# Kernel tuning notes

Hardware: AMD Instinct MI355X
Metric: run time of the kernel (lower is better)

The kernel has to match this reference:

```python
"""Hybrid autoregressive decoder trunk (DEPTH layers).

Each layer (pre-RMSNorm before every sub-layer, plain residual adds):
  1. h += 1/2 * SwiGLU_1(norm(h))                        (macaron first half-step)
  2. h += W_out [ S5-SSM group | Diff-attention group ]   (parallel head groups reading one
     normalised input through ONE combined input projection; outputs concatenated)
  3. h += CrossAttn(norm(h), norm(mem))                   (4 heads into 256 memory tokens)
  4. h += 1/2 * SwiGLU_2(norm(h))                        (macaron second half-step)
final RMSNorm.

Inputs: x (BATCH, SEQ, D_MODEL), mem (BATCH, MEM_LEN, D_MODEL), per-layer parameters stacked
along a leading DEPTH axis, one T5 relative-bias table (NUM_BUCKETS, DIFF_HEADS) shared by all layers.
Output: (BATCH, SEQ, D_MODEL).
"""
import math
import jax, jax.numpy as jnp
from jax import lax


D_MODEL = 1024
BATCH = 4
SEQ = 8192
DEPTH = 2

MEM_LEN = 256
SSM_WIDTH = D_MODEL // 2
SSM_GROUP = 16
SSM_GROUPS = SSM_WIDTH // SSM_GROUP
SSM_STATE = 64
DIFF_WIDTH = D_MODEL - SSM_WIDTH
DIFF_HEADS = 4
DIFF_V_DIM = DIFF_WIDTH // DIFF_HEADS
DIFF_QK_DIM = DIFF_V_DIM // 2
MIX_WIDTH = SSM_WIDTH + DIFF_WIDTH
IN_PROJ_WIDTH = SSM_WIDTH + 3 * DIFF_WIDTH
XATTN_HEADS = 4
XATTN_HEAD_DIM = D_MODEL // XATTN_HEADS
D_FF = ((8 * D_MODEL // 3 + 127) // 128) * 128
NUM_BUCKETS = 32
MAX_DISTANCE = 128
Q_BLOCK = 128
EPS = 1e-6


def rms_norm(x, gain):
    x32 = x.astype(jnp.float32)
    y = x32 * lax.rsqrt(jnp.mean(x32 * x32, axis=-1, keepdims=True) + EPS)
    return (y * gain.astype(jnp.float32)).astype(x.dtype)


def swiglu(x, w_gate, w_up, w_down):
    return (jax.nn.silu(x @ w_gate) * (x @ w_up)) @ w_down


def rel_bucket(rel):
    """T5 unidirectional bucket of distance rel = q_pos - k_pos (negative -> bucket 0, masked later)."""
    n = jnp.maximum(rel, 0)
    max_exact = NUM_BUCKETS // 2
    n_f = jnp.maximum(n, 1).astype(jnp.float32)
    large = max_exact + (jnp.log(n_f / max_exact) / math.log(MAX_DISTANCE / max_exact)
                         * (NUM_BUCKETS - max_exact)).astype(jnp.int32)
    large = jnp.minimum(large, NUM_BUCKETS - 1)
    return jnp.where(n < max_exact, n, large)


def s5_scan(u, lam_re, lam_im, b_re, b_im, c_re, c_im, d, log_dt):
    """u: (B, L, G, H) real. Complex diagonal state (G, P) per group, ZOH discretisation.
    Returns Re(C state) + D * u, shape (B, L, G, H), float32."""
    f32 = jnp.float32
    u32 = u.astype(f32)
    lam = lax.complex(jnp.minimum(lam_re.astype(f32), -1e-4), lam_im.astype(f32))
    dt = jnp.exp(log_dt.astype(f32))[:, None]
    lam_bar = jnp.exp(lam * dt)
    b = lax.complex(b_re.astype(f32), b_im.astype(f32))
    b_bar = ((lam_bar - 1.0) / lam)[:, :, None] * b
    bu = jnp.einsum('gph,blgh->blgp', b_bar, u32.astype(jnp.complex64))
    a = jnp.broadcast_to(lam_bar, (1, u.shape[1]) + lam_bar.shape)

    def combine(e_i, e_j):
        a_i, b_i = e_i
        a_j, b_j = e_j
        return a_j * a_i, a_j * b_i + b_j

    _, states = lax.associative_scan(combine, (a, bu), axis=1)
    c = lax.complex(c_re.astype(f32), c_im.astype(f32))
    return jnp.real(jnp.einsum('ghp,blgp->blgh', c, states)) + d.astype(f32) * u32


def diff_attention(q, k, v, lam, rel_bias):
    """Causal differential attention swept over 128-query blocks.
    q, k: (B, L, H, 2, dqk); v: (B, L, H, dv); lam scalar; rel_bias (NUM_BUCKETS, H)."""
    f32 = jnp.float32
    B, L = q.shape[0], q.shape[1]
    nb = L // Q_BLOCK
    scale = DIFF_QK_DIM ** -0.5
    k32 = k.astype(f32)
    v32 = v.astype(f32)
    q_blocks = q.astype(f32).reshape(B, nb, Q_BLOCK, DIFF_HEADS, 2, DIFF_QK_DIM).transpose(1, 0, 2, 3, 4, 5)
    starts = jnp.arange(nb, dtype=jnp.int32) * Q_BLOCK
    k_pos = jnp.arange(L, dtype=jnp.int32)
    table = rel_bias.astype(f32)

    def block(args):
        qb, start = args
        rel = (start + jnp.arange(Q_BLOCK, dtype=jnp.int32))[:, None] - k_pos[None, :]
        bias = table[rel_bucket(rel)].transpose(2, 0, 1)
        s = jnp.einsum('bqhmd,bkhmd->bhmqk', qb, k32) * scale + bias[None, :, None]
        s = jnp.where(rel >= 0, s, -jnp.inf)
        p = jax.nn.softmax(s, axis=-1)
        a = p[:, :, 0] - lam * p[:, :, 1]
        return jnp.einsum('bhqk,bkhe->bqhe', a, v32)

    out = lax.map(block, (q_blocks, starts))
    return out.transpose(1, 0, 2, 3, 4).reshape(B, L, DIFF_HEADS, DIFF_V_DIM)


def hybrid_mixer(u, w_in, lam_re, lam_im, b_re, b_im, c_re, c_im, d, log_dt, w_glu, b_glu,
                 ssm_out_norm, lq1, lk1, lq2, lk2, subln, w_out, rel_bias, lam_init):
    f32 = jnp.float32
    B, L, _ = u.shape
    z = u @ w_in
    o0 = SSM_WIDTH
    ssm_in = z[..., :o0].reshape(B, L, SSM_GROUPS, SSM_GROUP)
    q = z[..., o0:o0 + DIFF_WIDTH].reshape(B, L, DIFF_HEADS, 2, DIFF_QK_DIM)
    k = z[..., o0 + DIFF_WIDTH:o0 + 2 * DIFF_WIDTH].reshape(B, L, DIFF_HEADS, 2, DIFF_QK_DIM)
    v = z[..., o0 + 2 * DIFF_WIDTH:].reshape(B, L, DIFF_HEADS, DIFF_V_DIM)

    y = s5_scan(ssm_in, lam_re, lam_im, b_re, b_im, c_re, c_im, d, log_dt).reshape(B, L, SSM_WIDTH)
    y = jax.nn.gelu(y).astype(u.dtype) @ w_glu + b_glu
    y_val, y_gate = jnp.split(y, 2, axis=-1)
    y_ssm = rms_norm(y_val * jax.nn.sigmoid(y_gate), ssm_out_norm)

    lam = (jnp.exp(jnp.sum(lq1.astype(f32) * lk1.astype(f32)))
           - jnp.exp(jnp.sum(lq2.astype(f32) * lk2.astype(f32))) + lam_init)
    o = diff_attention(q, k, v, lam, rel_bias)
    o = rms_norm(o, subln) * (1.0 - lam_init)
    y_attn = o.reshape(B, L, DIFF_WIDTH).astype(u.dtype)

    return jnp.concatenate([y_ssm.astype(u.dtype), y_attn], axis=-1) @ w_out


def memory_cross_attention(hq, m, wq, wkv, wo):
    f32 = jnp.float32
    B, L, _ = hq.shape
    q = (hq @ wq).reshape(B, L, XATTN_HEADS, XATTN_HEAD_DIM)
    kv = (m @ wkv).reshape(B, m.shape[1], 2, XATTN_HEADS, XATTN_HEAD_DIM)
    s = jnp.einsum('bqhd,bkhd->bhqk', q.astype(f32), kv[:, :, 0].astype(f32)) * XATTN_HEAD_DIM ** -0.5
    p = jax.nn.softmax(s, axis=-1)
    o = jnp.einsum('bhqk,bkhd->bqhd', p, kv[:, :, 1].astype(f32)).astype(hq.dtype)
    return o.reshape(B, L, D_MODEL) @ wo


def setup_inputs(seed: int = 0) -> dict:
    key = jax.random.key(seed)
    ks = jax.random.split(key, 40)
    f32 = jnp.float32

    def nrm(k, shape, scale):
        return jax.random.normal(k, shape, f32) * scale

    def gain(k, shape):
        return 1.0 + 0.01 * jax.random.normal(k, shape, f32)

    Lr, D, F, G, P, H = DEPTH, D_MODEL, D_FF, SSM_GROUPS, SSM_STATE, SSM_GROUP
    lam_im0 = jnp.broadcast_to(math.pi * jnp.arange(P, dtype=f32), (Lr, G, P))
    return {
        "x": nrm(ks[0], (BATCH, SEQ, D), 1.0),
        "mem": nrm(ks[1], (BATCH, MEM_LEN, D), 1.0),
        "rel_bias": nrm(ks[2], (NUM_BUCKETS, DIFF_HEADS), 0.5),
        "ffn1_norm": gain(ks[3], (Lr, D)),
        "ffn1_w_gate": nrm(ks[4], (Lr, D, F), D ** -0.5),
        "ffn1_w_up": nrm(ks[5], (Lr, D, F), D ** -0.5),
        "ffn1_w_down": nrm(ks[6], (Lr, F, D), F ** -0.5),
        "mix_norm": gain(ks[7], (Lr, D)),
        "w_in": nrm(ks[8], (Lr, D, IN_PROJ_WIDTH), D ** -0.5),
        "ssm_lambda_re": -0.5 + 0.01 * jax.random.normal(ks[9], (Lr, G, P), f32),
        "ssm_lambda_im": lam_im0 + 0.01 * jax.random.normal(ks[10], (Lr, G, P), f32),
        "ssm_b_re": nrm(ks[11], (Lr, G, P, H), (2.0 * H) ** -0.5),
        "ssm_b_im": nrm(ks[12], (Lr, G, P, H), (2.0 * H) ** -0.5),
        "ssm_c_re": nrm(ks[13], (Lr, G, H, P), (2.0 * P) ** -0.5),
        "ssm_c_im": nrm(ks[14], (Lr, G, H, P), (2.0 * P) ** -0.5),
        "ssm_d": nrm(ks[15], (Lr, G, H), 1.0),
        "ssm_log_dt": jax.random.uniform(ks[16], (Lr, G), f32, math.log(1e-3), math.log(1e-1)),
        "ssm_w_glu": nrm(ks[17], (Lr, SSM_WIDTH, 2 * SSM_WIDTH), SSM_WIDTH ** -0.5),
        "ssm_b_glu": nrm(ks[18], (Lr, 2 * SSM_WIDTH), 0.01),
        "ssm_out_norm": gain(ks[19], (Lr, SSM_WIDTH)),
        "diff_lambda_q1": nrm(ks[20], (Lr, DIFF_QK_DIM), 0.1),
        "diff_lambda_k1": nrm(ks[21], (Lr, DIFF_QK_DIM), 0.1),
        "diff_lambda_q2": nrm(ks[22], (Lr, DIFF_QK_DIM), 0.1),
        "diff_lambda_k2": nrm(ks[23], (Lr, DIFF_QK_DIM), 0.1),
        "diff_subln": gain(ks[24], (Lr, DIFF_V_DIM)),
        "w_out": nrm(ks[25], (Lr, MIX_WIDTH, D), MIX_WIDTH ** -0.5),
        "xattn_norm": gain(ks[26], (Lr, D)),
        "mem_norm": gain(ks[27], (Lr, D)),
        "xattn_wq": nrm(ks[28], (Lr, D, D), D ** -0.5),
        "xattn_wkv": nrm(ks[29], (Lr, D, 2 * D), D ** -0.5),
        "xattn_wo": nrm(ks[30], (Lr, D, D), D ** -0.5),
        "ffn2_norm": gain(ks[31], (Lr, D)),
        "ffn2_w_gate": nrm(ks[32], (Lr, D, F), D ** -0.5),
        "ffn2_w_up": nrm(ks[33], (Lr, D, F), D ** -0.5),
        "ffn2_w_down": nrm(ks[34], (Lr, F, D), F ** -0.5),
        "final_norm": gain(ks[35], (D,)),
    }


def reference(x, mem, rel_bias, ffn1_norm, ffn1_w_gate, ffn1_w_up, ffn1_w_down, mix_norm, w_in,
              ssm_lambda_re, ssm_lambda_im, ssm_b_re, ssm_b_im, ssm_c_re, ssm_c_im, ssm_d,
              ssm_log_dt, ssm_w_glu, ssm_b_glu, ssm_out_norm, diff_lambda_q1, diff_lambda_k1,
              diff_lambda_q2, diff_lambda_k2, diff_subln, w_out, xattn_norm, mem_norm, xattn_wq,
              xattn_wkv, xattn_wo, ffn2_norm, ffn2_w_gate, ffn2_w_up, ffn2_w_down, final_norm):
    h = x
    for l in range(DEPTH):
        lam_init = 0.8 - 0.6 * math.exp(-0.3 * l)
        h = h + 0.5 * swiglu(rms_norm(h, ffn1_norm[l]), ffn1_w_gate[l], ffn1_w_up[l], ffn1_w_down[l])
        h = h + hybrid_mixer(rms_norm(h, mix_norm[l]), w_in[l], ssm_lambda_re[l], ssm_lambda_im[l],
                             ssm_b_re[l], ssm_b_im[l], ssm_c_re[l], ssm_c_im[l], ssm_d[l],
                             ssm_log_dt[l], ssm_w_glu[l], ssm_b_glu[l], ssm_out_norm[l],
                             diff_lambda_q1[l], diff_lambda_k1[l], diff_lambda_q2[l],
                             diff_lambda_k2[l], diff_subln[l], w_out[l], rel_bias, lam_init)
        h = h + memory_cross_attention(rms_norm(h, xattn_norm[l]), rms_norm(mem, mem_norm[l]),
                                       xattn_wq[l], xattn_wkv[l], xattn_wo[l])
        h = h + 0.5 * swiglu(rms_norm(h, ffn2_norm[l]), ffn2_w_gate[l], ffn2_w_up[l], ffn2_w_down[l])
    return rms_norm(h, final_norm)
```

## Files before the change

kernel.hip:

```cpp
#include <hip/hip_runtime.h>
#include <hip/hip_cooperative_groups.h>
#include <cstdio>
#include <cstdint>
namespace cg = cooperative_groups;

#define LAS __attribute__((address_space(3)))
typedef unsigned short bf16_t;
typedef short bf16x8 __attribute__((ext_vector_type(8)));
typedef float f32x4 __attribute__((ext_vector_type(4)));
typedef float f32x2 __attribute__((ext_vector_type(2)));
typedef unsigned u32x4 __attribute__((ext_vector_type(4)));
typedef unsigned u32x2 __attribute__((ext_vector_type(2)));
typedef __bf16 bf16x2_t __attribute__((ext_vector_type(2)));

#ifndef PROBE
#define PROBE 0
#endif
#ifndef DEBUG_CHECK
#define DEBUG_CHECK 0
#endif

constexpr int D = 1024, BATCH = 4, SEQ = 8192, T = BATCH * SEQ, DEPTH = 2, MEM = 256, FF = 2816;
constexpr int SSMW = 512, NG = 32, NP = 64, CH = 32  , NCH = SEQ / CH  , UPW = 640  ;
constexpr float EPS = 1e-6f, LOG2E = 1.4426950408889634f;

constexpr size_t MiB = 1u << 20;
constexpr size_t WS_CTL = 0;
constexpr size_t WS_SS = 1 * MiB;
constexpr size_t WS_SSM_SS = WS_SS + 9 * (size_t)T * 4;
constexpr size_t WS_SMALL = 3 * MiB;
constexpr size_t WS_MEMN = 4 * MiB;
constexpr size_t WS_KX = 8 * MiB;
constexpr size_t WS_VXT = 12 * MiB;
constexpr size_t WS_W = 16 * MiB, W_LAYER = 76 * MiB;
constexpr size_t W_GU1 = 0, W_D1 = 11 * MiB, W_GU2 = 16 * MiB + MiB / 2, W_D2 = 27 * MiB + MiB / 2, W_IN = 33 * MiB, W_GLU = 37 * MiB, W_OUT = 38 * MiB,
                 W_Q = 40 * MiB, W_KV = 42 * MiB, W_O = 46 * MiB, W_BM = 48 * MiB, W_MT = 56 * MiB;
constexpr size_t WS_HB = WS_W + 2 * W_LAYER;
constexpr size_t WS_AR = WS_HB + 64 * MiB;
constexpr size_t AR_UP = 0, AR_Q = 40 * MiB, AR_K = 72 * MiB, AR_VT = 104 * MiB, AR_Y = 136 * MiB, AR_MIX = 168 * MiB;
constexpr size_t AR_QX = 0, AR_P = 64 * MiB, AR_OX = 128 * MiB, AR_HID = 0;
constexpr size_t WS_END = WS_AR + 234 * MiB;

constexpr int LDS_BYTES = 147456;
constexpr int LDS_RED = 131072; constexpr int LDS_XB = 131072 + 8192;

struct Args { const float* in[36]; float* out; unsigned char* ws; };
typedef const __attribute__((address_space(4))) Args* KArgsP;
#define KARGS() ({ KArgsP _p = (KArgsP)__builtin_amdgcn_kernarg_segment_ptr(); asm volatile("" : "+s"(_p)); _p; })

__device__ __forceinline__ unsigned cvtpk(float lo, float hi) { f32x2 v = {lo, hi}; bf16x2_t b = __builtin_convertvector(v, bf16x2_t); return __builtin_bit_cast(unsigned, b); }
__device__ __forceinline__ float bf2f(bf16_t x) { return __uint_as_float((unsigned)x << 16); }
__device__ __forceinline__ float wave_sum(float v) {
#pragma unroll
    for (int o = 1; o < 64; o <<= 1) v += __shfl_xor(v, o);
    return v;
}
__device__ __forceinline__ float fq_sum(float v) { v += __shfl_xor(v, 16); v += __shfl_xor(v, 32); return v; }
__device__ __forceinline__ float max3f(float a, float b, float c) { float r; asm("v_max3_f32 %0, %1, %2, %3" : "=v"(r) : "v"(a), "v"(b), "v"(c)); return r; }
__device__ __forceinline__ float xl_max(float v) {
    u32x2 r = __builtin_amdgcn_permlane32_swap(__float_as_uint(v), __float_as_uint(v), false, false); v = fmaxf(__uint_as_float(r[0]), __uint_as_float(r[1]));
    r = __builtin_amdgcn_permlane16_swap(__float_as_uint(v), __float_as_uint(v), false, false); return fmaxf(__uint_as_float(r[0]), __uint_as_float(r[1]));
}
__device__ __forceinline__ float fq_max(float v) { v = fmaxf(v, __shfl_xor(v, 16)); v = fmaxf(v, __shfl_xor(v, 32)); return v; }
__device__ __forceinline__ u32x4 pack8(f32x4 a, f32x4 b) { u32x4 w; w.x = cvtpk(a[0], a[1]); w.y = cvtpk(a[2], a[3]); w.z = cvtpk(b[0], b[1]); w.w = cvtpk(b[2], b[3]); return w; }
__device__ __forceinline__ float fast_exp2(float x) { return __builtin_amdgcn_exp2f(x); }
__device__ __forceinline__ float fast_rcp(float x) { return __builtin_amdgcn_rcpf(x); }
__device__ __forceinline__ float sigmoidf_(float x) { return fast_rcp(1.f + fast_exp2(-x * LOG2E)); }


#define XB_TMO      128
#define XB_XCNT(j)  (256  + 64 * (j))
#define XB_XSUB(j)  (1280 + 64 * (j))
#define XB_XGEN(j)  (2304 + 64 * (j))
#define XB_TOP      3328
#define XB_TOPGEN   3392
#define XCD_BAR_WORDS 3456
#define XB_SPIN_CAP (1u << 22)
__device__ __forceinline__ unsigned xb_ld(unsigned* p)              { return __hip_atomic_load(p, __ATOMIC_RELAXED, __HIP_MEMORY_SCOPE_AGENT); }
__device__ __forceinline__ unsigned xb_add(unsigned* p, unsigned v) { return __hip_atomic_fetch_add(p, v, __ATOMIC_RELAXED, __HIP_MEMORY_SCOPE_AGENT); }
__device__ __forceinline__ unsigned xb_xcc_id() { return (unsigned)__builtin_amdgcn_s_getreg((3 << 11) | 20) & 0xFu; }
#define XB_SPIN(cond, bar) do { unsigned _sp = 0; while (cond) { __builtin_amdgcn_s_sleep(1); \
    if ((++_sp & 255u) == 0u) { if (xb_ld(&(bar)[XB_TMO])) break; if (_sp > XB_SPIN_CAP) { atomicAdd(&(bar)[XB_TMO], 1u); break; } } } } while (0)
struct XcdBarrier { unsigned* bar; unsigned x; volatile LAS unsigned* st; };
__device__ __forceinline__ XcdBarrier xcd_barrier_post(unsigned* bar, volatile LAS unsigned* st) {
// ... 184 lines not shown
#undef PG8_BAR
#undef PG8_SCHED
}

typedef f32x4 (&AccRef)[2][2][4][2];

struct EpiFfnUp {
    static constexpr bool AFTER_DRAIN = false;
    bf16_t* H; const float* ss;
    __device__ __forceinline__ void operator()(AccRef acc, const Unit& u, int wr, int wc, int fr, int fq) const {
#pragma unroll
        for (int ai = 0; ai < 2; ++ai)
#pragma unroll
            for (int m = 0; m < 4; ++m) {
                const int row = u.pm * 256 + ai * 128 + wr * 64 + m * 16 + fr;
                const float rs = rsqrtf(ss[row] * (1.f / D) + EPS);
                f32x4 o[2];
#pragma unroll
                for (int n = 0; n < 2; ++n)
#pragma unroll
                    for (int j = 0; j < 4; ++j) { const float g = acc[ai][0][m][n][j] * rs, up = acc[ai][1][m][n][j] * rs; o[n][j] = g * sigmoidf_(g) * up; }
                *(u32x4*)(H + (size_t)row * FF + u.pn * 128 + wc * 32 + 8 * fq) = pack8(o[0], o[1]);
            }
    }
};
struct EpiResid {
    static constexpr bool AFTER_DRAIN = false;
    const float* hin; float* hout; bf16_t* hb; float* ssn; float scale;
    __device__ __forceinline__ void operator()(AccRef acc, const Unit& u, int wr, int wc, int fr, int fq) const {
#pragma unroll
        for (int ai = 0; ai < 2; ++ai)
#pragma unroll
            for (int m = 0; m < 4; ++m) {
                const int row = u.pm * 256 + ai * 128 + wr * 64 + m * 16 + fr; float part = 0.f;
#pragma unroll
                for (int bj = 0; bj < 2; ++bj) {
                    const size_t idx = (size_t)row * D + u.pn * 256 + bj * 128 + wc * 32 + 8 * fq;
                    const f32x4 o0 = *(const f32x4*)(hin + idx), o1 = *(const f32x4*)(hin + idx + 4);
                    const f32x4 v0 = o0 + acc[ai][bj][m][0] * scale, v1 = o1 + acc[ai][bj][m][1] * scale;
                    *(f32x4*)(hout + idx) = v0; *(f32x4*)(hout + idx + 4) = v1;
                    *(u32x4*)(hb + idx) = pack8(v0, v1);
                    part += (v0[0] * v0[0] + v0[1] * v0[1]) + (v0[2] * v0[2] + v0[3] * v0[3]) + (v1[0] * v1[0] + v1[1] * v1[1]) + (v1[2] * v1[2] + v1[3] * v1[3]);
                }
                part = fq_sum(part);
                if (fq == 0) atomicAdd(ssn + row, part);
            }
    }
};
struct EpiWin {
    static constexpr bool AFTER_DRAIN = false;
    unsigned char* arp; const float* ss;
    __device__ __forceinline__ void operator()(AccRef acc, const Unit& u, int wr, int wc, int fr, int fq) const {
        bf16_t* up = (bf16_t*)(arp + AR_UP); bf16_t* qb = (bf16_t*)(arp + AR_Q); bf16_t* kb = (bf16_t*)(arp + AR_K); bf16_t* vt = (bf16_t*)(arp + AR_VT);
        const int sel = u.pn >> 1;
#pragma unroll
        for (int ai = 0; ai < 2; ++ai)
#pragma unroll
            for (int m = 0; m < 4; ++m) {
                const int row = u.pm * 256 + ai * 128 + wr * 64 + m * 16 + fr;
                float rs = rsqrtf(ss[row] * (1.f / D) + EPS);
                if (sel == 1) rs *= 0.125f * LOG2E;
                const int b = row >> 13, t = row & (SEQ - 1);
#pragma unroll
                for (int bj = 0; bj < 2; ++bj) {
                    const int c = (u.pn & 1) * 256 + bj * 128 + wc * 32 + 8 * fq;
                    const f32x4 v0 = acc[ai][bj][m][0] * rs, v1 = acc[ai][bj][m][1] * rs;
                    if (sel == 0) { const int g = c >> 4, hi0 = c & 15;
                        *(u32x4*)(up + ((size_t)((b * NG + g) * NCH + (t >> 5))) * UPW + (t & 31) * 16 + hi0) = pack8(v0, v1);
                    } else if (sel == 1) { *(u32x4*)(qb + (size_t)row * 512 + c) = pack8(v0, v1);
                    } else if (sel == 2) { *(u32x4*)(kb + (size_t)row * 512 + c) = pack8(v0, v1);
                    } else { const int h = c >> 7, dv = c & 127; bf16_t* p = vt + ((size_t)((b * 4 + h) * 128 + dv)) * SEQ + t;
                        const u32x4 w = pack8(v0, v1);
                        p[0] = (bf16_t)(w.x & 0xffff); p[SEQ] = (bf16_t)(w.x >> 16); p[2 * SEQ] = (bf16_t)(w.y & 0xffff); p[3 * SEQ] = (bf16_t)(w.y >> 16);
                        p[4 * SEQ] = (bf16_t)(w.z & 0xffff); p[5 * SEQ] = (bf16_t)(w.z >> 16); p[6 * SEQ] = (bf16_t)(w.w & 0xffff); p[7 * SEQ] = (bf16_t)(w.w >> 16);
                    }
// ... 31 lines not shown
        const f32x4 bv0 = *(const f32x4*)(bglu + c0), bv1 = *(const f32x4*)(bglu + c0 + 4), bg0 = *(const f32x4*)(bglu + 512 + c0), bg1 = *(const f32x4*)(bglu + 512 + c0 + 4);
#pragma unroll
        for (int ai = 0; ai < 2; ++ai)
#pragma unroll
            for (int m = 0; m < 4; ++m) {
                const int row = u.pm * 256 + ai * 128 + wr * 64 + m * 16 + fr;
                f32x4 o0, o1; float part = 0.f;
#pragma unroll
                for (int j = 0; j < 4; ++j) {
                    o0[j] = (acc[ai][0][m][0][j] + bv0[j]) * sigmoidf_(acc[ai][1][m][0][j] + bg0[j]);
                    o1[j] = (acc[ai][0][m][1][j] + bv1[j]) * sigmoidf_(acc[ai][1][m][1][j] + bg1[j]);
                    part += o0[j] * o0[j] + o1[j] * o1[j];
                }
                *(u32x4*)(mix + (size_t)row * D + c0) = pack8(o0, o1);
                part = fq_sum(part);
                if (fq == 0) atomicAdd(ssq + row, part);
            }
    }
};
struct EpiWq {
    static constexpr bool AFTER_DRAIN = false;
    bf16_t* O; const float* ss; float mul;
    __device__ __forceinline__ void operator()(AccRef acc, const Unit& u, int wr, int wc, int fr, int fq) const {
#pragma unroll
        for (int ai = 0; ai < 2; ++ai)
#pragma unroll
            for (int m = 0; m < 4; ++m) {
                const int row = u.pm * 256 + ai * 128 + wr * 64 + m * 16 + fr;
                const float rs = rsqrtf(ss[row] * (1.f / D) + EPS) * mul;
#pragma unroll
                for (int bj = 0; bj < 2; ++bj)
                    *(u32x4*)(O + (size_t)row * D + u.pn * 256 + bj * 128 + wc * 32 + 8 * fq) = pack8(acc[ai][bj][m][0] * rs, acc[ai][bj][m][1] * rs);
            }
    }
};
struct EpiWkv {
    static constexpr bool AFTER_DRAIN = false;
    bf16_t *kx, *vxt;
    __device__ __forceinline__ void operator()(AccRef acc, const Unit& u, int wr, int wc, int fr, int fq) const {
        const size_t lo = (size_t)u.bz * 1024 * 1024;
#pragma unroll
        for (int ai = 0; ai < 2; ++ai)
#pragma unroll
            for (int m = 0; m < 4; ++m) {
// ... 51 lines not shown
                if (fq == 0) red[1024 + rl * 4 + wc] = s;
            }
        asm volatile("s_waitcnt lgkmcnt(0)" ::: "memory"); __builtin_amdgcn_s_barrier(); asm volatile("" ::: "memory");
#pragma unroll
        for (int ai = 0; ai < 2; ++ai)
#pragma unroll
            for (int m = 0; m < 4; ++m) {
                const int rl = ai * 128 + wr * 64 + m * 16 + fr;
                const f32x4 r4 = *(const LAS f32x4*)(red + 1024 + rl * 4);
                const float inv = 1.f / ((r4[0] + r4[1]) + (r4[2] + r4[3]));
                const size_t row = (size_t)b * SEQ + u.pm * 256 + rl;
#pragma unroll
                for (int bj = 0; bj < 2; ++bj)
                    *(u32x4*)(P + row * D + h * 256 + bj * 128 + wc * 32 + 8 * fq) = pack8(acc[ai][bj][m][0] * inv, acc[ai][bj][m][1] * inv);
            }
    }
};
struct EpiPV {
    static constexpr bool AFTER_DRAIN = false;
    bf16_t* O;
    __device__ __forceinline__ void operator()(AccRef acc, const Unit& u, int wr, int wc, int fr, int fq) const {
        const int b = u.bz >> 2, h = u.bz & 3;
#pragma unroll
        for (int ai = 0; ai < 2; ++ai)
#pragma unroll
            for (int m = 0; m < 4; ++m) {
                const size_t row = (size_t)b * SEQ + u.pm * 256 + ai * 128 + wr * 64 + m * 16 + fr;
#pragma unroll
                for (int bj = 0; bj < 2; ++bj)
                    *(u32x4*)(O + row * D + h * 256 + bj * 128 + wc * 32 + 8 * fq) = pack8(acc[ai][bj][m][0], acc[ai][bj][m][1]);
// ... 98 lines not shown
        if (n < 128) { const int p = n >> 1, ri = n & 1, s = k0 >> 4, hi0 = k0 & 15; const f32x2 lm = lamtab[(CH - 1 - s) * 64 + p];
#pragma unroll
            for (int j = 0; j < 8; ++j) { const f32x2 b = bb[p * 16 + hi0 + j]; v[j] = ri ? (lm[0] * b[1] + lm[1] * b[0]) : (lm[0] * b[0] - lm[1] * b[1]); }
        } else {
#pragma unroll
            for (int j = 0; j < 8; ++j) v[j] = 0.f; }
        u32x4 o; o.x = cvtpk(v[0], v[1]); o.y = cvtpk(v[2], v[3]); o.z = cvtpk(v[4], v[5]); o.w = cvtpk(v[6], v[7]);
        *(u32x4*)(Bm + (size_t)n * 512 + k0) = o; }
    __syncthreads();
}

__device__ __forceinline__ void prologue(KArgsP a, LAS unsigned char* lds, int G) {
    unsigned char* ws = a->ws;
    int tid = threadIdx.x; asm volatile("" : "+v"(tid));
    const int lane = tid & 63, wave = tid >> 6, bid = blockIdx.x;
    { float* z = (float*)(ws + WS_SS) + T; const size_t n = (size_t)10 * T;
      for (size_t i = (size_t)bid * 512 + tid; i < n; i += (size_t)G * 512) z[i] = 0.f; }
    for (int it = bid; it < DEPTH * NG; it += G) { const int l = it >> 5, g = it & 31;
        ssm_matrices(a, l, g, lds, (bf16_t*)(ws + WS_W + l * W_LAYER + W_BM) + (size_t)g * 256 * 512, (bf16_t*)(ws + WS_W + l * W_LAYER + W_MT) + (size_t)g * 512 * UPW); }
    if (bid == 0) {
        float* sm = (float*)(ws + WS_SMALL);
        if (tid < 128) { const int l = tid >> 6, i = tid & 63;
            const float d1 = wave_sum(a->in[20][l * 64 + i] * a->in[21][l * 64 + i]), d2 = wave_sum(a->in[22][l * 64 + i] * a->in[23][l * 64 + i]);
            if (i == 0) sm[l] = expf(d1) - expf(d2) + (0.8f - 0.6f * expf(-0.3f * (float)l)); }
        for (int idx = tid; idx < 4 * 132; idx += 512) { const int h = idx / 132, n = idx % 132; int bk;
            if (n < 16) bk = n; else { const float nf = (float)n; int lg = 16 + (int)(logf(nf / 16.f) / 2.0794415416798357f * 16.f); bk = lg < 31 ? lg : 31; }
            sm[16 + idx] = a->in[2][bk * 4 + h] * LOG2E; }
    }
    { LAS float* scr = (LAS float*)(lds + wave * 16384);
      const int gw = bid * 8 + wave, NGW = G * 8;
      for (int it = gw; it < DEPTH * 12288; it += NGW) {
          const int l = it / 12288; int r = it % 12288; unsigned char* wl = ws + WS_W + l * W_LAYER;
// ... 6 lines not shown
          if (r < 1408) { transpose_item(a->in[34] + (size_t)l * FF * D, FF, D, (bf16_t*)(wl + W_D2), false, 1, 0, none, scr, r, lane); continue; } r -= 1408;
          if (r < 1024) { transpose_item(a->in[8] + (size_t)l * D * 2048, D, 2048, (bf16_t*)(wl + W_IN), false, 1, 0, GainSpec{a->in[7] + l * D, nullptr, 0.f}, scr, r, lane); continue; } r -= 1024;
          if (r < 256) { transpose_item(a->in[17] + (size_t)l * 512 * 1024, 512, 1024, (bf16_t*)(wl + W_GLU), true, 512, 0, none, scr, r, lane); continue; } r -= 256;
          if (r < 512) { transpose_item(a->in[25] + (size_t)l * D * D, D, D, (bf16_t*)(wl + W_OUT), false, 1, 0, GainSpec{a->in[19] + l * 512, a->in[24] + l * 128, 1.f - (0.8f - 0.6f * expf(-0.3f * (float)l))}, scr, r, lane); continue; } r -= 512;
          if (r < 512) { transpose_item(a->in[28] + (size_t)l * D * D, D, D, (bf16_t*)(wl + W_Q), false, 1, 0, GainSpec{a->in[26] + l * D, nullptr, 0.f}, scr, r, lane); continue; } r -= 512;
          if (r < 1024) { transpose_item(a->in[29] + (size_t)l * D * 2048, D, 2048, (bf16_t*)(wl + W_KV), false, 1, 0, none, scr, r, lane); continue; } r -= 1024;
          transpose_item(a->in[30] + (size_t)l * D * D, D, D, (bf16_t*)(wl + W_O), false, 1, 0, none, scr, r, lane);
      }
      for (int row = gw; row < T + DEPTH * BATCH * MEM; row += NGW) {
          const bool ismem = row >= T; const int mr = row - T, l = mr >> 10, mrow = mr & 1023;
          const float* src = ismem ? a->in[1] + (size_t)mrow * D : a->in[0] + (size_t)row * D;
          f32x4 v[4]; float s = 0.f;
#pragma unroll
          for (int j = 0; j < 4; ++j) { v[j] = *((const f32x4*)src + lane + 64 * j); s += (v[j][0] * v[j][0] + v[j][1] * v[j][1]) + (v[j][2] * v[j][2] + v[j][3] * v[j][3]); }
          s = wave_sum(s);
          if (!ismem) { if (lane == 0) ((float*)(ws + WS_SS))[row] = s;
#pragma unroll
              for (int j = 0; j < 4; ++j) *((u32x2*)(ws + WS_HB + (size_t)row * D * 2) + lane + 64 * j) = (u32x2){cvtpk(v[j][0], v[j][1]), cvtpk(v[j][2], v[j][3])};
          } else { const float rs = rsqrtf(s * (1.f / D) + EPS); const float* gn = a->in[27] + l * D;
#pragma unroll
              for (int j = 0; j < 4; ++j) { const f32x4 gg = *((const f32x4*)gn + lane + 64 * j);
                  *((u32x2*)(ws + WS_MEMN + ((size_t)l * 1024 + mrow) * D * 2) + lane + 64 * j) = (u32x2){cvtpk(v[j][0] * rs * gg[0], v[j][1] * rs * gg[1]), cvtpk(v[j][2] * rs * gg[2], v[j][3] * rs * gg[3])}; }
          }
      }
    }
}

constexpr int AT_KROW = 256, AT_VROW = 128, AT_KBUF = 64 * AT_KROW, AT_VBUF = 128 * AT_VROW;
constexpr int AT_K0 = 0, AT_V0 = 2 * AT_KBUF, AT_BIAS = AT_V0 + 2 * AT_VBUF;

__device__ __forceinline__ void attn_qblock(int b, int h, int q0, float lam, LAS unsigned char* lds, const bf16_t* qbuf, const bf16_t* kbuf, const bf16_t* vT, bf16_t* mix, const float* bias_g) {
// ... 157 lines not shown
    if (!(d <= atol + rtol * fabsf(ref))) atomicAdd(ctl + 64 + id, 1u);
}
#endif

__global__ void __launch_bounds__(512, 2) fwd_kernel(Args a) {
    extern __shared__ __attribute__((aligned(16))) unsigned char lds_raw[];
    LAS unsigned char* lds = (LAS unsigned char*)lds_raw;
    cg::grid_group grid = cg::this_grid();
    const int G = gridDim.x;
#define PH KArgsP ka = KARGS(); int bid = blockIdx.x, G = gridDim.x, tidl = threadIdx.x; asm volatile("" : "+s"(bid), "+s"(G), "+v"(tidl)); const int lane = tidl & 63, wave = tidl >> 6; (void)lane; (void)wave; unsigned char* ws = ka->ws; float* ssb = (float*)(ws + WS_SS); float* ssm_ss = (float*)(ws + WS_SSM_SS); const float* smalls = (const float*)(ws + WS_SMALL); \
    bf16_t* hb = (bf16_t*)(ws + WS_HB); unsigned char* ar = ws + WS_AR; unsigned char* wl = ws + WS_W + l * W_LAYER; float* hbuf = ka->out; \
    (void)ssb; (void)ssm_ss; (void)smalls; (void)hb; (void)ar; (void)wl; (void)hbuf;
    if (threadIdx.x < 2) ((LAS unsigned*)(lds + LDS_XB))[threadIdx.x] = 0u;
    __syncthreads();
    XcdBarrier xbar = xcd_barrier_post((unsigned*)(KARGS()->ws + WS_CTL) + 1024, (volatile LAS unsigned*)(lds + LDS_XB));
    prologue(KARGS(), lds, G);
    grid.sync();
#define GSYNC() xcd_barrier(xbar)

    for (int l = 0; l < DEPTH; ++l) {
        if (PROBE == 4) { for (int rep = 0; rep < 10; ++rep) GSYNC(); }
        for (int rep = 0; rep < (PROBE == 2 ? 2 : 1); ++rep)
        { PH StdSched S; S.init(T, 2 * FF, G, bid, D, D); EpiFfnUp E{(bf16_t*)(ar + AR_HID), ssb + (size_t)(4 * l + 0) * T};
          gemm_phase<EpiFfnUp, StdSched, false>(lds, hb, (const bf16_t*)(wl + W_GU1), D, D, D, S, E); }
        GSYNC();
        { PH StdSched S; S.init(T, D, G, bid, FF, FF); EpiResid E{l == 0 ? ka->in[0] : hbuf, hbuf, hb, ssb + (size_t)(4 * l + 1) * T, 0.5f};
          gemm_phase<EpiResid, StdSched, false>(lds, (const bf16_t*)(ar + AR_HID), (const bf16_t*)(wl + W_D1), FF, FF, FF, S, E); }
        GSYNC();
        for (int rep = 0; rep < (PROBE == 3 ? 2 : 1); ++rep)
        { PH StdSched S; S.init(T, 2048, G, bid, D, D); EpiWin E{ar, ssb + (size_t)(4 * l + 1) * T};
          gemm_phase<EpiWin, StdSched, false>(lds, hb, (const bf16_t*)(wl + W_IN), D, D, D, S, E); }
        GSYNC();
        for (int rep = 0; rep < (PROBE == 3 ? 2 : 1); ++rep)
        if ((int)blockIdx.x < 128) { PH Ssm1Sched S{bid}; EpiSsm1 E{(bf16_t*)(ar + AR_UP), ka->in[9] + (size_t)l * NG * NP, ka->in[10] + (size_t)l * NG * NP, ka->in[16] + (size_t)l * NG};
          gemm_phase<EpiSsm1, Ssm1Sched, false>(lds, (const bf16_t*)(ar + AR_UP), (const bf16_t*)(wl + W_BM), UPW, 512, 512, S, E); }
        else if (l == 0) { PH WkvSched S{G, bid}; EpiWkv E{(bf16_t*)(ws + WS_KX), (bf16_t*)(ws + WS_VXT)};
          gemm_phase<EpiWkv, WkvSched, false>(lds, (const bf16_t*)(ws + WS_MEMN), (const bf16_t*)(ws + WS_W + W_KV), D, D, D, S, E); }
        GSYNC();
        for (int rep = 0; rep < (PROBE == 3 ? 2 : 1); ++rep)
        { PH Ssm2Sched S{G, bid}; EpiSsm2 E{(bf16_t*)(ar + AR_Y)};
          gemm_phase<EpiSsm2, Ssm2Sched, false>(lds, (const bf16_t*)(ar + AR_UP), (const bf16_t*)(wl + W_MT), UPW, UPW, UPW, S, E); }
        GSYNC();
        { PH StdSched S; S.init(T, 1024, G, bid, 512, 512); EpiGlu E{(bf16_t*)(ar + AR_MIX), ka->in[18] + (size_t)l * 1024, ssm_ss + (size_t)l * T};
          gemm_phase<EpiGlu, StdSched, false>(lds, (const bf16_t*)(ar + AR_Y), (const bf16_t*)(wl + W_GLU), 512, 512, 512, S, E); }
        GSYNC();
        { PH const float lam = smalls[l];
          for (int rep = 0; rep < (PROBE == 1 ? 2 : 1); ++rep)
          for (int uidx = bid; uidx < 512; uidx += G) { const int bh = uidx >> 5, j = uidx & 31, b = bh >> 2, h = bh & 3;
              attn_qblock(b, h, j * 128, lam, lds, (const bf16_t*)(ar + AR_Q), (const bf16_t*)(ar + AR_K), (const bf16_t*)(ar + AR_VT), (bf16_t*)(ar + AR_MIX), smalls + 16);
              attn_qblock(b, h, (63 - j) * 128, lam, lds, (const bf16_t*)(ar + AR_Q), (const bf16_t*)(ar + AR_K), (const bf16_t*)(ar + AR_VT), (bf16_t*)(ar + AR_MIX), smalls + 16); }
          bf16_t* mix = (bf16_t*)(ar + AR_MIX); const float* sq = ssm_ss + (size_t)l * T;
          for (int row = bid * 8 + wave; row < T; row += G * 8) { const float rs = rsqrtf(sq[row] * (1.f / 512.f) + EPS);
              u32x4* p = (u32x4*)(mix + (size_t)row * D) + lane; u32x4 v = *p;
              v.x = cvtpk(__uint_as_float(v.x << 16) * rs, __uint_as_float(v.x & 0xffff0000u) * rs); v.y = cvtpk(__uint_as_float(v.y << 16) * rs, __uint_as_float(v.y & 0xffff0000u) * rs);
              v.z = cvtpk(__uint_as_float(v.z << 16) * rs, __uint_as_float(v.z & 0xffff0000u) * rs); v.w = cvtpk(__uint_as_float(v.w << 16) * rs, __uint_as_float(v.w & 0xffff0000u) * rs);
              *p = v; } }
        GSYNC();
        { PH StdSched S; S.init(T, D, G, bid, D, D); EpiResid E{hbuf, hbuf, hb, ssb + (size_t)(4 * l + 2) * T, 1.f};
          gemm_phase<EpiResid, StdSched, false>(lds, (const bf16_t*)(ar + AR_MIX), (const bf16_t*)(wl + W_OUT), D, D, D, S, E); }
        GSYNC();
        for (int rep = 0; rep < (PROBE == 3 ? 2 : 1); ++rep)
        { PH StdSched S; S.init(T, D, G, bid, D, D); EpiWq E{(bf16_t*)(ar + AR_QX), ssb + (size_t)(4 * l + 2) * T, 0.0625f * LOG2E};
          gemm_phase<EpiWq, StdSched, false>(lds, hb, (const bf16_t*)(wl + W_Q), D, D, D, S, E); }
        GSYNC();
        for (int rep = 0; rep < (PROBE == 3 ? 2 : 1); ++rep)
        { PH XaSched S{G, bid, (unsigned)MEM * 1024, 256u}; EpiSoftmax E{(bf16_t*)(ar + AR_P), (LAS float*)(lds + LDS_RED)};
          gemm_phase<EpiSoftmax, XaSched, true>(lds, (const bf16_t*)(ar + AR_QX), (const bf16_t*)(ws + WS_KX) + (size_t)l * 1024 * 1024, D, D, 256, S, E); }
        GSYNC();
        for (int rep = 0; rep < (PROBE == 3 ? 2 : 1); ++rep)
        { PH XaSched S{G, bid, 4u * 65536u, 65536u}; EpiPV E{(bf16_t*)(ar + AR_OX)};
          gemm_phase<EpiPV, XaSched, false>(lds, (const bf16_t*)(ar + AR_P), (const bf16_t*)(ws + WS_VXT) + (size_t)l * 1024 * 1024, D, 256, 256, S, E); }
        GSYNC();
        { PH StdSched S; S.init(T, D, G, bid, D, D); EpiResid E{hbuf, hbuf, hb, ssb + (size_t)(4 * l + 3) * T, 1.f};
          gemm_phase<EpiResid, StdSched, false>(lds, (const bf16_t*)(ar + AR_OX), (const bf16_t*)(wl + W_O), D, D, D, S, E); }
        GSYNC();
        for (int rep = 0; rep < (PROBE == 2 ? 2 : 1); ++rep)
        { PH StdSched S; S.init(T, 2 * FF, G, bid, D, D); EpiFfnUp E{(bf16_t*)(ar + AR_HID), ssb + (size_t)(4 * l + 3) * T};
          gemm_phase<EpiFfnUp, StdSched, false>(lds, hb, (const bf16_t*)(wl + W_GU2), D, D, D, S, E); }
        GSYNC();
        { PH StdSched S; S.init(T, D, G, bid, FF, FF); EpiResid E{hbuf, hbuf, hb, ssb + (size_t)(4 * l + 4) * T, 0.5f};
          gemm_phase<EpiResid, StdSched, false>(lds, (const bf16_t*)(ar + AR_HID), (const bf16_t*)(wl + W_D2), FF, FF, FF, S, E); }
        GSYNC();
    }
    { const int l = 0; PH const float* sq = ssb + (size_t)8 * T; const float* gn = ka->in[35];
      for (int row = bid * 8 + wave; row < T; row += G * 8) { const float rs = rsqrtf(sq[row] * (1.f / D) + EPS);
#pragma unroll
          for (int j = 0; j < 4; ++j) { f32x4* p = (f32x4*)(hbuf + (size_t)row * D) + lane + 64 * j; const f32x4 gg = *((const f32x4*)gn + lane + 64 * j); f32x4 v = *p;
              v[0] *= rs * gg[0]; v[1] *= rs * gg[1]; v[2] *= rs * gg[2]; v[3] *= rs * gg[3]; *p = v; } } }
}

extern "C" void kernel_launch(void* const* d_in, const int* in_sizes, int n_in, void* d_out, int out_size, void* d_ws, size_t ws_size, hipStream_t stream) {
    static int grid = 0;
    if (grid == 0) {
        if (n_in != 36 || out_size != T * D || ws_size < WS_END) { fprintf(stderr, "kernel_launch: unexpected problem (n_in %d out %d ws %zu)\n", n_in, out_size, ws_size); grid = -1; return; }
        int dev = 0, cus = 0, per_cu = 0;
        if (hipGetDevice(&dev) != hipSuccess || hipDeviceGetAttribute(&cus, hipDeviceAttributeMultiprocessorCount, dev) != hipSuccess) { grid = -1; return; }
        if (hipFuncSetAttribute((const void*)fwd_kernel, hipFuncAttributeMaxDynamicSharedMemorySize, LDS_BYTES) != hipSuccess) { fprintf(stderr, "hipFuncSetAttribute failed\n"); grid = -1; return; }
        if (hipOccupancyMaxActiveBlocksPerMultiprocessor(&per_cu, (const void*)fwd_kernel, 512, LDS_BYTES) != hipSuccess || per_cu < 1) { fprintf(stderr, "occupancy query: %d\n", per_cu); }
        (void)hipGetLastError();
        grid = cus;
        if (grid != 256) fprintf(stderr, "kernel_launch: %d CUs (expected 256)\n", grid);
    }
    if (grid < 0) return;
// ... 9 lines not shown
```

Before: 5.241 ms.

## Keep residual stream in bf16 only and replace sum-of-squares atomics with slot writes

Drops the fp32 residual copy: residual epilogues now read and write only the bf16 hidden buffer, and the final norm reads bf16 and writes fp32 output. Per-row sum-of-squares atomics become plain stores into 16 per-row partial slots that consumers sum, removing the buffer zeroing pass. It also flips a template flag on several GEMM phases and adds probe-only paths. The cost is bf16 rounding of the residual at each step, which accumulates error across layers.

```diff
diff --git a/kernel.hip b/kernel.hip
--- a/kernel.hip
+++ b/kernel.hip
@@ -26,8 +26,8 @@
 
 constexpr size_t MiB = 1u << 20;
 constexpr size_t WS_CTL = 0;
-constexpr size_t WS_SS = 1 * MiB;
-constexpr size_t WS_SSM_SS = WS_SS + 9 * (size_t)T * 4;
+constexpr size_t WS_SS = 466 * MiB;
+constexpr size_t WS_SSM_SS = WS_SS + 9 * (size_t)T * 64;
 constexpr size_t WS_SMALL = 3 * MiB;
 constexpr size_t WS_MEMN = 4 * MiB;
 constexpr size_t WS_KX = 8 * MiB;
@@ -39,7 +39,7 @@
 constexpr size_t WS_AR = WS_HB + 64 * MiB;
 constexpr size_t AR_UP = 0, AR_Q = 40 * MiB, AR_K = 72 * MiB, AR_VT = 104 * MiB, AR_Y = 136 * MiB, AR_MIX = 168 * MiB;
 constexpr size_t AR_QX = 0, AR_P = 64 * MiB, AR_OX = 128 * MiB, AR_HID = 0;
-constexpr size_t WS_END = WS_AR + 234 * MiB;
+constexpr size_t WS_END = WS_SSM_SS + 2 * (size_t)T * 64;
 
 constexpr int LDS_BYTES = 147456;
 constexpr int LDS_RED = 131072; constexpr int LDS_XB = 131072 + 8192;
@@ -68,6 +68,10 @@
 __device__ __forceinline__ float sigmoidf_(float x) { return fast_rcp(1.f + fast_exp2(-x * LOG2E)); }
 
 
+__device__ __forceinline__ float ss_sum16(const float* ss16, int row) {
+    const f32x4* p = (const f32x4*)(ss16 + (size_t)row * 16); const f32x4 a = p[0], b = p[1], c = p[2], d = p[3];
+    return (((a[0] + a[1]) + (a[2] + a[3])) + ((b[0] + b[1]) + (b[2] + b[3]))) + (((c[0] + c[1]) + (c[2] + c[3])) + ((d[0] + d[1]) + (d[2] + d[3])));
+}
 #define XB_TMO      128
 #define XB_XCNT(j)  (256  + 64 * (j))
 #define XB_XSUB(j)  (1280 + 64 * (j))
@@ -282,7 +286,7 @@
 #pragma unroll
             for (int m = 0; m < 4; ++m) {
                 const int row = u.pm * 256 + ai * 128 + wr * 64 + m * 16 + fr;
-                const float rs = rsqrtf(ss[row] * (1.f / D) + EPS);
+                const float rs = rsqrtf(ss_sum16(ss, row) * (1.f / D) + EPS);
                 f32x4 o[2];
 #pragma unroll
                 for (int n = 0; n < 2; ++n)
@@ -294,7 +298,7 @@
 };
 struct EpiResid {
     static constexpr bool AFTER_DRAIN = false;
-    const float* hin; float* hout; bf16_t* hb; float* ssn; float scale;
+    bf16_t* hb; float* ssn; float scale;
     __device__ __forceinline__ void operator()(AccRef acc, const Unit& u, int wr, int wc, int fr, int fq) const {
 #pragma unroll
         for (int ai = 0; ai < 2; ++ai)
@@ -304,14 +308,16 @@
 #pragma unroll
                 for (int bj = 0; bj < 2; ++bj) {
                     const size_t idx = (size_t)row * D + u.pn * 256 + bj * 128 + wc * 32 + 8 * fq;
-                    const f32x4 o0 = *(const f32x4*)(hin + idx), o1 = *(const f32x4*)(hin + idx + 4);
-                    const f32x4 v0 = o0 + acc[ai][bj][m][0] * scale, v1 = o1 + acc[ai][bj][m][1] * scale;
-                    *(f32x4*)(hout + idx) = v0; *(f32x4*)(hout + idx + 4) = v1;
+                    const u32x4 ow = *(const u32x4*)(hb + idx);
+                    f32x4 v0, v1;
+                    v0[0] = __uint_as_float(ow.x << 16); v0[1] = __uint_as_float(ow.x & 0xffff0000u); v0[2] = __uint_as_float(ow.y << 16); v0[3] = __uint_as_float(ow.y & 0xffff0000u);
+                    v1[0] = __uint_as_float(ow.z << 16); v1[1] = __uint_as_float(ow.z & 0xffff0000u); v1[2] = __uint_as_float(ow.w << 16); v1[3] = __uint_as_float(ow.w & 0xffff0000u);
+                    v0 = v0 + acc[ai][bj][m][0] * scale; v1 = v1 + acc[ai][bj][m][1] * scale;
                     *(u32x4*)(hb + idx) = pack8(v0, v1);
                     part += (v0[0] * v0[0] + v0[1] * v0[1]) + (v0[2] * v0[2] + v0[3] * v0[3]) + (v1[0] * v1[0] + v1[1] * v1[1]) + (v1[2] * v1[2] + v1[3] * v1[3]);
                 }
                 part = fq_sum(part);
-                if (fq == 0) atomicAdd(ssn + row, part);
+                if (fq == 0) ssn[(size_t)row * 16 + u.pn * 4 + wc] = part;
             }
     }
 };
@@ -326,7 +332,7 @@
 #pragma unroll
             for (int m = 0; m < 4; ++m) {
                 const int row = u.pm * 256 + ai * 128 + wr * 64 + m * 16 + fr;
-                float rs = rsqrtf(ss[row] * (1.f / D) + EPS);
+                float rs = rsqrtf(ss_sum16(ss, row) * (1.f / D) + EPS);
                 if (sel == 1) rs *= 0.125f * LOG2E;
                 const int b = row >> 13, t = row & (SEQ - 1);
 #pragma unroll
@@ -388,7 +394,7 @@
                 }
                 *(u32x4*)(mix + (size_t)row * D + c0) = pack8(o0, o1);
                 part = fq_sum(part);
-                if (fq == 0) atomicAdd(ssq + row, part);
+                if (fq == 0) ssq[(size_t)row * 16 + u.pn * 4 + wc] = part;
             }
     }
 };
@@ -401,7 +407,7 @@
 #pragma unroll
             for (int m = 0; m < 4; ++m) {
                 const int row = u.pm * 256 + ai * 128 + wr * 64 + m * 16 + fr;
-                const float rs = rsqrtf(ss[row] * (1.f / D) + EPS) * mul;
+                const float rs = rsqrtf(ss_sum16(ss, row) * (1.f / D) + EPS) * mul;
 #pragma unroll
                 for (int bj = 0; bj < 2; ++bj)
                     *(u32x4*)(O + (size_t)row * D + u.pn * 256 + bj * 128 + wc * 32 + 8 * fq) = pack8(acc[ai][bj][m][0] * rs, acc[ai][bj][m][1] * rs);
@@ -483,6 +489,22 @@
                 for (int bj = 0; bj < 2; ++bj)
                     *(u32x4*)(P + row * D + h * 256 + bj * 128 + wc * 32 + 8 * fq) = pack8(acc[ai][bj][m][0] * inv, acc[ai][bj][m][1] * inv);
             }
+    }
+};
+struct EpiNull {
+    static constexpr bool AFTER_DRAIN = false;
+    float* sink;
+    __device__ __forceinline__ void operator()(AccRef acc, const Unit& u, int wr, int wc, int fr, int fq) const {
+        float t = 0.f;
+#pragma unroll
+        for (int ai = 0; ai < 2; ++ai)
+#pragma unroll
+            for (int bj = 0; bj < 2; ++bj)
+#pragma unroll
+                for (int m = 0; m < 4; ++m)
+#pragma unroll
+                    for (int n = 0; n < 2; ++n) t += acc[ai][bj][m][n][0] + acc[ai][bj][m][n][1] + acc[ai][bj][m][n][2] + acc[ai][bj][m][n][3];
+        if (t == 12345.678f) sink[u.pm] = t;
     }
 };
 struct EpiPV {
@@ -611,8 +633,6 @@
     unsigned char* ws = a->ws;
     int tid = threadIdx.x; asm volatile("" : "+v"(tid));
     const int lane = tid & 63, wave = tid >> 6, bid = blockIdx.x;
-    { float* z = (float*)(ws + WS_SS) + T; const size_t n = (size_t)10 * T;
-      for (size_t i = (size_t)bid * 512 + tid; i < n; i += (size_t)G * 512) z[i] = 0.f; }
     for (int it = bid; it < DEPTH * NG; it += G) { const int l = it >> 5, g = it & 31;
         ssm_matrices(a, l, g, lds, (bf16_t*)(ws + WS_W + l * W_LAYER + W_BM) + (size_t)g * 256 * 512, (bf16_t*)(ws + WS_W + l * W_LAYER + W_MT) + (size_t)g * 512 * UPW); }
     if (bid == 0) {
@@ -649,7 +669,7 @@
 #pragma unroll
           for (int j = 0; j < 4; ++j) { v[j] = *((const f32x4*)src + lane + 64 * j); s += (v[j][0] * v[j][0] + v[j][1] * v[j][1]) + (v[j][2] * v[j][2] + v[j][3] * v[j][3]); }
           s = wave_sum(s);
-          if (!ismem) { if (lane == 0) ((float*)(ws + WS_SS))[row] = s;
+          if (!ismem) { if (lane < 16) ((float*)(ws + WS_SS))[(size_t)row * 16 + lane] = lane == 0 ? s : 0.f;
 #pragma unroll
               for (int j = 0; j < 4; ++j) *((u32x2*)(ws + WS_HB + (size_t)row * D * 2) + lane + 64 * j) = (u32x2){cvtpk(v[j][0], v[j][1]), cvtpk(v[j][2], v[j][3])};
           } else { const float rs = rsqrtf(s * (1.f / D) + EPS); const float* gn = a->in[27] + l * D;
@@ -837,22 +857,25 @@
     if (threadIdx.x < 2) ((LAS unsigned*)(lds + LDS_XB))[threadIdx.x] = 0u;
     __syncthreads();
     XcdBarrier xbar = xcd_barrier_post((unsigned*)(KARGS()->ws + WS_CTL) + 1024, (volatile LAS unsigned*)(lds + LDS_XB));
-    prologue(KARGS(), lds, G);
+    for (int rep = 0; rep < (PROBE == 5 ? 2 : 1); ++rep) prologue(KARGS(), lds, G);
     grid.sync();
 #define GSYNC() xcd_barrier(xbar)
 
     for (int l = 0; l < DEPTH; ++l) {
         if (PROBE == 4) { for (int rep = 0; rep < 10; ++rep) GSYNC(); }
         for (int rep = 0; rep < (PROBE == 2 ? 2 : 1); ++rep)
-        { PH StdSched S; S.init(T, 2 * FF, G, bid, D, D); EpiFfnUp E{(bf16_t*)(ar + AR_HID), ssb + (size_t)(4 * l + 0) * T};
-          gemm_phase<EpiFfnUp, StdSched, false>(lds, hb, (const bf16_t*)(wl + W_GU1), D, D, D, S, E); }
-        GSYNC();
-        { PH StdSched S; S.init(T, D, G, bid, FF, FF); EpiResid E{l == 0 ? ka->in[0] : hbuf, hbuf, hb, ssb + (size_t)(4 * l + 1) * T, 0.5f};
-          gemm_phase<EpiResid, StdSched, false>(lds, (const bf16_t*)(ar + AR_HID), (const bf16_t*)(wl + W_D1), FF, FF, FF, S, E); }
+        { PH StdSched S; S.init(T, 2 * FF, G, bid, D, D); EpiFfnUp E{(bf16_t*)(ar + AR_HID), ssb + (size_t)(4 * l + 0) * T * 16};
+          gemm_phase<EpiFfnUp, StdSched, true>(lds, hb, (const bf16_t*)(wl + W_GU1), D, D, D, S, E); }
+        GSYNC();
+        if (PROBE == 6) { PH StdSched S; S.init(T, D, G, bid, FF, FF); EpiNull E{(float*)(ws + WS_CTL + 20000)};
+          gemm_phase<EpiNull, StdSched, false>(lds, (const bf16_t*)(ar + AR_HID), (const bf16_t*)(wl + W_D1), FF, FF, FF, S, E); }
+        for (int rep = (PROBE == 7 ? 0 : 1); rep < 2; ++rep)
+        { PH StdSched S; S.init(T, D, G, bid, FF, FF); EpiResid E{hb, ssb + (size_t)(4 * l + 1) * T * 16, (PROBE == 7 && rep == 0) ? 0.f : 0.5f};
+          gemm_phase<EpiResid, StdSched, true>(lds, (const bf16_t*)(ar + AR_HID), (const bf16_t*)(wl + W_D1), FF, FF, FF, S, E); }
         GSYNC();
         for (int rep = 0; rep < (PROBE == 3 ? 2 : 1); ++rep)
-        { PH StdSched S; S.init(T, 2048, G, bid, D, D); EpiWin E{ar, ssb + (size_t)(4 * l + 1) * T};
-          gemm_phase<EpiWin, StdSched, false>(lds, hb, (const bf16_t*)(wl + W_IN), D, D, D, S, E); }
+        { PH StdSched S; S.init(T, 2048, G, bid, D, D); EpiWin E{ar, ssb + (size_t)(4 * l + 1) * T * 16};
+          gemm_phase<EpiWin, StdSched, true>(lds, hb, (const bf16_t*)(wl + W_IN), D, D, D, S, E); }
         GSYNC();
         for (int rep = 0; rep < (PROBE == 3 ? 2 : 1); ++rep)
         if ((int)blockIdx.x < 128) { PH Ssm1Sched S{bid}; EpiSsm1 E{(bf16_t*)(ar + AR_UP), ka->in[9] + (size_t)l * NG * NP, ka->in[10] + (size_t)l * NG * NP, ka->in[16] + (size_t)l * NG};
@@ -864,27 +887,29 @@
         { PH Ssm2Sched S{G, bid}; EpiSsm2 E{(bf16_t*)(ar + AR_Y)};
           gemm_phase<EpiSsm2, Ssm2Sched, false>(lds, (const bf16_t*)(ar + AR_UP), (const bf16_t*)(wl + W_MT), UPW, UPW, UPW, S, E); }
         GSYNC();
-        { PH StdSched S; S.init(T, 1024, G, bid, 512, 512); EpiGlu E{(bf16_t*)(ar + AR_MIX), ka->in[18] + (size_t)l * 1024, ssm_ss + (size_t)l * T};
-          gemm_phase<EpiGlu, StdSched, false>(lds, (const bf16_t*)(ar + AR_Y), (const bf16_t*)(wl + W_GLU), 512, 512, 512, S, E); }
+        for (int rep = 0; rep < (PROBE == 8 ? 2 : 1); ++rep)
+        { PH StdSched S; S.init(T, 1024, G, bid, 512, 512); EpiGlu E{(bf16_t*)(ar + AR_MIX), ka->in[18] + (size_t)l * 1024, ssm_ss + (size_t)l * T * 16};
+          gemm_phase<EpiGlu, StdSched, true>(lds, (const bf16_t*)(ar + AR_Y), (const bf16_t*)(wl + W_GLU), 512, 512, 512, S, E); }
         GSYNC();
         { PH const float lam = smalls[l];
           for (int rep = 0; rep < (PROBE == 1 ? 2 : 1); ++rep)
           for (int uidx = bid; uidx < 512; uidx += G) { const int bh = uidx >> 5, j = uidx & 31, b = bh >> 2, h = bh & 3;
               attn_qblock(b, h, j * 128, lam, lds, (const bf16_t*)(ar + AR_Q), (const bf16_t*)(ar + AR_K), (const bf16_t*)(ar + AR_VT), (bf16_t*)(ar + AR_MIX), smalls + 16);
               attn_qblock(b, h, (63 - j) * 128, lam, lds, (const bf16_t*)(ar + AR_Q), (const bf16_t*)(ar + AR_K), (const bf16_t*)(ar + AR_VT), (bf16_t*)(ar + AR_MIX), smalls + 16); }
-          bf16_t* mix = (bf16_t*)(ar + AR_MIX); const float* sq = ssm_ss + (size_t)l * T;
-          for (int row = bid * 8 + wave; row < T; row += G * 8) { const float rs = rsqrtf(sq[row] * (1.f / 512.f) + EPS);
+          bf16_t* mix = (bf16_t*)(ar + AR_MIX); const float* sq = ssm_ss + (size_t)l * T * 16;
+          for (int row = bid * 8 + wave; row < T; row += G * 8) { const float rs = rsqrtf(ss_sum16(sq, row) * (1.f / 512.f) + EPS);
               u32x4* p = (u32x4*)(mix + (size_t)row * D) + lane; u32x4 v = *p;
               v.x = cvtpk(__uint_as_float(v.x << 16) * rs, __uint_as_float(v.x & 0xffff0000u) * rs); v.y = cvtpk(__uint_as_float(v.y << 16) * rs, __uint_as_float(v.y & 0xffff0000u) * rs);
               v.z = cvtpk(__uint_as_float(v.z << 16) * rs, __uint_as_float(v.z & 0xffff0000u) * rs); v.w = cvtpk(__uint_as_float(v.w << 16) * rs, __uint_as_float(v.w & 0xffff0000u) * rs);
               *p = v; } }
         GSYNC();
-        { PH StdSched S; S.init(T, D, G, bid, D, D); EpiResid E{hbuf, hbuf, hb, ssb + (size_t)(4 * l + 2) * T, 1.f};
-          gemm_phase<EpiResid, StdSched, false>(lds, (const bf16_t*)(ar + AR_MIX), (const bf16_t*)(wl + W_OUT), D, D, D, S, E); }
+        for (int rep = (PROBE == 7 ? 0 : 1); rep < 2; ++rep)
+        { PH StdSched S; S.init(T, D, G, bid, D, D); EpiResid E{hb, ssb + (size_t)(4 * l + 2) * T * 16, (PROBE == 7 && rep == 0) ? 0.f : 1.f};
+          gemm_phase<EpiResid, StdSched, true>(lds, (const bf16_t*)(ar + AR_MIX), (const bf16_t*)(wl + W_OUT), D, D, D, S, E); }
         GSYNC();
         for (int rep = 0; rep < (PROBE == 3 ? 2 : 1); ++rep)
-        { PH StdSched S; S.init(T, D, G, bid, D, D); EpiWq E{(bf16_t*)(ar + AR_QX), ssb + (size_t)(4 * l + 2) * T, 0.0625f * LOG2E};
-          gemm_phase<EpiWq, StdSched, false>(lds, hb, (const bf16_t*)(wl + W_Q), D, D, D, S, E); }
+        { PH StdSched S; S.init(T, D, G, bid, D, D); EpiWq E{(bf16_t*)(ar + AR_QX), ssb + (size_t)(4 * l + 2) * T * 16, 0.0625f * LOG2E};
+          gemm_phase<EpiWq, StdSched, true>(lds, hb, (const bf16_t*)(wl + W_Q), D, D, D, S, E); }
         GSYNC();
         for (int rep = 0; rep < (PROBE == 3 ? 2 : 1); ++rep)
         { PH XaSched S{G, bid, (unsigned)MEM * 1024, 256u}; EpiSoftmax E{(bf16_t*)(ar + AR_P), (LAS float*)(lds + LDS_RED)};
@@ -894,22 +919,30 @@
         { PH XaSched S{G, bid, 4u * 65536u, 65536u}; EpiPV E{(bf16_t*)(ar + AR_OX)};
           gemm_phase<EpiPV, XaSched, false>(lds, (const bf16_t*)(ar + AR_P), (const bf16_t*)(ws + WS_VXT) + (size_t)l * 1024 * 1024, D, 256, 256, S, E); }
         GSYNC();
-        { PH StdSched S; S.init(T, D, G, bid, D, D); EpiResid E{hbuf, hbuf, hb, ssb + (size_t)(4 * l + 3) * T, 1.f};
-          gemm_phase<EpiResid, StdSched, false>(lds, (const bf16_t*)(ar + AR_OX), (const bf16_t*)(wl + W_O), D, D, D, S, E); }
+        for (int rep = (PROBE == 7 ? 0 : 1); rep < 2; ++rep)
+        { PH StdSched S; S.init(T, D, G, bid, D, D); EpiResid E{hb, ssb + (size_t)(4 * l + 3) * T * 16, (PROBE == 7 && rep == 0) ? 0.f : 1.f};
+          gemm_phase<EpiResid, StdSched, true>(lds, (const bf16_t*)(ar + AR_OX), (const bf16_t*)(wl + W_O), D, D, D, S, E); }
         GSYNC();
         for (int rep = 0; rep < (PROBE == 2 ? 2 : 1); ++rep)
-        { PH StdSched S; S.init(T, 2 * FF, G, bid, D, D); EpiFfnUp E{(bf16_t*)(ar + AR_HID), ssb + (size_t)(4 * l + 3) * T};
-          gemm_phase<EpiFfnUp, StdSched, false>(lds, hb, (const bf16_t*)(wl + W_GU2), D, D, D, S, E); }
-        GSYNC();
-        { PH StdSched S; S.init(T, D, G, bid, FF, FF); EpiResid E{hbuf, hbuf, hb, ssb + (size_t)(4 * l + 4) * T, 0.5f};
-          gemm_phase<EpiResid, StdSched, false>(lds, (const bf16_t*)(ar + AR_HID), (const bf16_t*)(wl + W_D2), FF, FF, FF, S, E); }
-        GSYNC();
-    }
-    { const int l = 0; PH const float* sq = ssb + (size_t)8 * T; const float* gn = ka->in[35];
-      for (int row = bid * 8 + wave; row < T; row += G * 8) { const float rs = rsqrtf(sq[row] * (1.f / D) + EPS);
-#pragma unroll
-          for (int j = 0; j < 4; ++j) { f32x4* p = (f32x4*)(hbuf + (size_t)row * D) + lane + 64 * j; const f32x4 gg = *((const f32x4*)gn + lane + 64 * j); f32x4 v = *p;
-              v[0] *= rs * gg[0]; v[1] *= rs * gg[1]; v[2] *= rs * gg[2]; v[3] *= rs * gg[3]; *p = v; } } }
+        { PH StdSched S; S.init(T, 2 * FF, G, bid, D, D); EpiFfnUp E{(bf16_t*)(ar + AR_HID), ssb + (size_t)(4 * l + 3) * T * 16};
+          gemm_phase<EpiFfnUp, StdSched, true>(lds, hb, (const bf16_t*)(wl + W_GU2), D, D, D, S, E); }
+        GSYNC();
+        if (PROBE == 6) { PH StdSched S; S.init(T, D, G, bid, FF, FF); EpiNull E{(float*)(ws + WS_CTL + 20000)};
+          gemm_phase<EpiNull, StdSched, false>(lds, (const bf16_t*)(ar + AR_HID), (const bf16_t*)(wl + W_D2), FF, FF, FF, S, E); }
+        for (int rep = (PROBE == 7 ? 0 : 1); rep < 2; ++rep)
+        { PH StdSched S; S.init(T, D, G, bid, FF, FF); EpiResid E{hb, ssb + (size_t)(4 * l + 4) * T * 16, (PROBE == 7 && rep == 0) ? 0.f : 0.5f};
+          gemm_phase<EpiResid, StdSched, true>(lds, (const bf16_t*)(ar + AR_HID), (const bf16_t*)(wl + W_D2), FF, FF, FF, S, E); }
+        GSYNC();
+    }
+    { const int l = 0; PH const float* sq = ssb + (size_t)8 * T * 16; const float* gn = ka->in[35];
+      for (int row = bid * 8 + wave; row < T; row += G * 8) { const float rs = rsqrtf(ss_sum16(sq, row) * (1.f / D) + EPS);
+#pragma unroll
+          for (int j = 0; j < 2; ++j) { const u32x4 w = *((const u32x4*)(hb + (size_t)row * D) + lane + 64 * j);
+              const f32x4 g0 = *((const f32x4*)gn + 2 * (lane + 64 * j)), g1 = *((const f32x4*)gn + 2 * (lane + 64 * j) + 1);
+              f32x4 v0, v1;
+              v0[0] = __uint_as_float(w.x << 16) * rs * g0[0]; v0[1] = __uint_as_float(w.x & 0xffff0000u) * rs * g0[1]; v0[2] = __uint_as_float(w.y << 16) * rs * g0[2]; v0[3] = __uint_as_float(w.y & 0xffff0000u) * rs * g0[3];
+              v1[0] = __uint_as_float(w.z << 16) * rs * g1[0]; v1[1] = __uint_as_float(w.z & 0xffff0000u) * rs * g1[1]; v1[2] = __uint_as_float(w.w << 16) * rs * g1[2]; v1[3] = __uint_as_float(w.w & 0xffff0000u) * rs * g1[3];
+              f32x4* op = (f32x4*)(hbuf + (size_t)row * D) + 2 * (lane + 64 * j); op[0] = v0; op[1] = v1; } } }
 }
 
 extern "C" void kernel_launch(void* const* d_in, const int* in_sizes, int n_in, void* d_out, int out_size, void* d_ws, size_t ws_size, hipStream_t stream) {
```

After: 4.807 ms. 1.09x faster.
